# Optimization experiments

Measured on AMD Instinct MI355X. Metric: run time of the kernel, lower is better.

Reference implementation:

```python
"""Hybrid decoder trunk: DEPTH layers, each a parallel-branch token-mixing sub-layer followed by a squared-ReLU MLP sub-layer.

Token-mixing sub-layer (Griffin-style parallel merge):
  h = adaLN(RMSNorm(x), c)
  z = h @ W_in   (one combined projection; columns partitioned among the GLA heads, DSA heads,
                  DSA indexer and the two branch gates)
  y_gla = GLA(z)   chunked gated linear attention, 4 heads, output width D_MODEL
  y_dsa = DSA(z)   lightning-indexer top-k sparse attention over gathered MLA-style latent keys,
                   16 heads, T5 relative bias, output width D_MODEL
  x = x + gate1(c) * ((sigmoid(g_gla) * y_gla + sigmoid(g_dsa) * y_dsa) @ W_out)
Channel sub-layer: x = x + gate2(c) * (relu(adaLN(RMSNorm(x), c) @ W1)^2 @ W2)
Final RMSNorm.

Inputs: x (BATCH, SEQ, D_MODEL), c (BATCH, D_MODEL), per-layer weights stacked on a leading DEPTH axis,
one T5 relative-bias table (REL_BUCKETS, DSA_HEADS) shared by all layers.
Output: (BATCH, SEQ, D_MODEL).
"""
import math
import jax, jax.numpy as jnp
from jax import lax

D_MODEL = 2048
BATCH = 2
SEQ = 4096
DEPTH = 2

GLA_HEADS = 4
GLA_HEAD_K = D_MODEL // (2 * GLA_HEADS)
GLA_HEAD_V = D_MODEL // GLA_HEADS
GLA_GATE_RANK = 16
GLA_GATE_NORMALIZER = 16.0
GLA_CHUNK = 64
GLA_QK_W = GLA_HEADS * GLA_HEAD_K
GLA_V_W = GLA_HEADS * GLA_HEAD_V

DSA_HEADS = 16
DSA_HEAD_DIM = D_MODEL // DSA_HEADS
DSA_LATENT = 256
DSA_TOPK = 256
DSA_Q_BLOCK = 128
IDX_HEADS = 16
IDX_DIM = 64
DSA_Q_W = DSA_HEADS * DSA_LATENT

REL_BUCKETS = 32
REL_MAX_DIST = 128

D_FF = 4 * D_MODEL
N_MOD = 6
EPS = 1e-6

IN_SIZES = (GLA_QK_W, GLA_QK_W, GLA_V_W, GLA_GATE_RANK, GLA_V_W,
            DSA_Q_W, DSA_LATENT, IDX_HEADS * IDX_DIM, IDX_DIM, IDX_HEADS,
            D_MODEL, D_MODEL)
N_IN = sum(IN_SIZES)


def rms_norm(x, g):
    xf = x.astype(jnp.float32)
    y = xf * lax.rsqrt(jnp.mean(xf * xf, axis=-1, keepdims=True) + EPS)
    return (y * g.astype(jnp.float32)).astype(x.dtype)


def split_cols(z):
    parts, off = [], 0
    for s in IN_SIZES:
        parts.append(z[..., off:off + s])
        off += s
    return parts


def rel_bucket(dist):
    """T5 unidirectional bucket of a non-negative distance t - s (int32)."""
    max_exact = REL_BUCKETS // 2
    d = jnp.maximum(dist, 0)
    df = jnp.maximum(d, 1).astype(jnp.float32)
    large = max_exact + (jnp.log(df / max_exact) / math.log(REL_MAX_DIST / max_exact)
                         * (REL_BUCKETS - max_exact)).astype(jnp.int32)
    large = jnp.minimum(large, REL_BUCKETS - 1)
    return jnp.where(d < max_exact, d, large)


def gla_branch(q, k, v, a_low, r, w_a2, b_a, g_norm):
    """Chunked gated linear attention. q,k: (B,S,GLA_QK_W); v,r: (B,S,GLA_V_W). Returns (B,S,GLA_V_W)."""
    B, S, _ = q.shape
    H, dk, dv, C = GLA_HEADS, GLA_HEAD_K, GLA_HEAD_V, GLA_CHUNK
    n = S // C
    f32 = jnp.float32
    qf = q.reshape(B, S, H, dk).astype(f32) * (dk ** -0.5)
    kf = k.reshape(B, S, H, dk).astype(f32)
    vf = v.reshape(B, S, H, dv).astype(f32)
    g = jax.nn.log_sigmoid((a_low @ w_a2 + b_a).astype(f32)) / GLA_GATE_NORMALIZER
    g = g.reshape(B, S, H, dk)

    def to_chunks(t):
        return t.reshape(B, n, C, H, t.shape[-1]).transpose(1, 0, 3, 2, 4)

    tril = jnp.tril(jnp.ones((C, C), dtype=bool))

    def step(state, inp):
        qc, kc, vc, gc = inp
        b = jnp.cumsum(gc, axis=2)
        o_inter = jnp.einsum('bhcd,bhde->bhce', qc * jnp.exp(b), state)
        diff = b[:, :, :, None, :] - b[:, :, None, :, :]
        decay = jnp.exp(jnp.where(tril[:, :, None], diff, -jnp.inf))
        attn = jnp.sum(qc[:, :, :, None, :] * kc[:, :, None, :, :] * decay, axis=-1)
        o = o_inter + jnp.einsum('bhij,bhje->bhie', attn, vc)
        b_last = b[:, :, -1:, :]
        state = (jnp.exp(b_last[:, :, 0, :])[..., None] * state
                 + jnp.einsum('bhcd,bhce->bhde', kc * jnp.exp(b_last - b), vc))
        return state, o

    state0 = jnp.zeros((B, H, dk, dv), f32)
    _, o = lax.scan(step, state0, (to_chunks(qf), to_chunks(kf), to_chunks(vf), to_chunks(g)))
    o = o.transpose(1, 0, 3, 2, 4).reshape(B, S, H, dv)
    o = o * lax.rsqrt(jnp.mean(o * o, axis=-1, keepdims=True) + EPS) * g_norm.astype(f32)
    o = o.reshape(B, S, GLA_V_W) * jax.nn.silu(r.astype(f32))
    return o.astype(q.dtype)


def dsa_branch(q_lat, kv_lat, iq, ik, iw, kv_g, w_uv, rel_bias):
    """Indexer-selected sparse attention. q_lat: (B,S,H*L); kv_lat: (B,S,L); iq: (B,S,Hi*Di);
    ik: (B,S,Di); iw: (B,S,Hi). Returns (B,S,DSA_HEADS*DSA_HEAD_DIM)."""
    B, S, _ = q_lat.shape
    k_sel = min(DSA_TOPK, S // 4)
    nb = S // DSA_Q_BLOCK
    f32 = jnp.float32
    kv = rms_norm(kv_lat, kv_g)
    q4 = q_lat.reshape(B, S, DSA_HEADS, DSA_LATENT)
    iq4 = iq.reshape(B, S, IDX_HEADS, IDX_DIM)
    kpos = jnp.arange(S, dtype=jnp.int32)

    def blocks(t):
        return t.reshape(B, nb, DSA_Q_BLOCK, *t.shape[2:]).swapaxes(0, 1)

    def one_block(inp):
        qb, iqb, iwb, start = inp
        qpos = start + jnp.arange(DSA_Q_BLOCK, dtype=jnp.int32)
        idx_logits = jax.nn.relu(jnp.einsum('bqhd,bkd->bqhk', iqb, ik).astype(f32) * (IDX_DIM ** -0.5))
        score = jnp.einsum('bqh,bqhk->bqk', iwb.astype(f32) * (IDX_HEADS ** -0.5), idx_logits)
        score = jnp.where(kpos[None, None, :] <= qpos[None, :, None], score, -jnp.inf)
        _, idx = lax.top_k(score, k_sel)
        sel = jax.vmap(lambda kvb, ib: kvb[ib])(kv, idx)
        rel = qpos[None, :, None] - idx
        bias = jnp.moveaxis(rel_bias[rel_bucket(rel)], -1, 2)
        logits = (jnp.einsum('bqhl,bqkl->bqhk', qb, sel).astype(f32) * (DSA_LATENT ** -0.5)
                  + bias.astype(f32))
        valid = (rel >= 0)[:, :, None, :]
        probs = jax.nn.softmax(jnp.where(valid, logits, -jnp.inf), axis=-1).astype(sel.dtype)
        o_lat = jnp.einsum('bqhk,bqkl->bqhl', probs, sel)
        o = jnp.einsum('bqhl,hld->bqhd', o_lat, w_uv)
        return o.reshape(B, DSA_Q_BLOCK, DSA_HEADS * DSA_HEAD_DIM)

    starts = jnp.arange(nb, dtype=jnp.int32) * DSA_Q_BLOCK
    out = lax.map(one_block, (blocks(q4), blocks(iq4), blocks(iw), starts))
    return out.swapaxes(0, 1).reshape(B, S, DSA_HEADS * DSA_HEAD_DIM)


def setup_inputs(seed: int = 0) -> dict:
    key = jax.random.key(seed)
    ks = jax.random.split(key, 17)
    f32 = jnp.float32
    D = D_MODEL
    nrm = lambda k, shape, s: jax.random.normal(k, shape, f32) * s
    return {
        "x": nrm(ks[0], (BATCH, SEQ, D), 1.0),
        "c": nrm(ks[1], (BATCH, D), 1.0),
        "w_mod": nrm(ks[2], (DEPTH, D, N_MOD * D), 0.5 * D ** -0.5),
        "b_mod": nrm(ks[3], (DEPTH, N_MOD * D), 0.02),
        "norm1_g": 1.0 + nrm(ks[4], (DEPTH, D), 0.02),
        "w_in": nrm(ks[5], (DEPTH, D, N_IN), D ** -0.5),
        "w_gate_up": nrm(ks[6], (DEPTH, GLA_GATE_RANK, GLA_QK_W), GLA_GATE_RANK ** -0.5),
        "b_gate": nrm(ks[7], (DEPTH, GLA_QK_W), 0.1),
        "gla_norm_g": 1.0 + nrm(ks[8], (DEPTH, GLA_HEAD_V), 0.02),
        "kv_norm_g": 1.0 + nrm(ks[9], (DEPTH, DSA_LATENT), 0.02),
        "w_uv": nrm(ks[10], (DEPTH, DSA_HEADS, DSA_LATENT, DSA_HEAD_DIM), DSA_LATENT ** -0.5),
        "w_out": nrm(ks[11], (DEPTH, D, D), D ** -0.5),
        "norm2_g": 1.0 + nrm(ks[12], (DEPTH, D), 0.02),
        "w_ff1": nrm(ks[13], (DEPTH, D, D_FF), D ** -0.5),
        "w_ff2": nrm(ks[14], (DEPTH, D_FF, D), D_FF ** -0.5),
        "rel_bias": nrm(ks[15], (REL_BUCKETS, DSA_HEADS), 0.5),
        "final_g": 1.0 + nrm(ks[16], (D,), 0.02),
    }


def reference(x, c, w_mod, b_mod, norm1_g, w_in, w_gate_up, b_gate, gla_norm_g, kv_norm_g,
              w_uv, w_out, norm2_g, w_ff1, w_ff2, rel_bias, final_g):
    c_act = jax.nn.silu(c)
    for l in range(DEPTH):
        mod = c_act @ w_mod[l] + b_mod[l]
        sh1, sc1, gt1, sh2, sc2, gt2 = [m[:, None, :] for m in jnp.split(mod, N_MOD, axis=-1)]

        h = rms_norm(x, norm1_g[l]) * (1.0 + sc1) + sh1
        (q_g, k_g, v_g, a_low, r_g, q_lat, kv_lat, iq, ik, iw,
         g_gla, g_dsa) = split_cols(h @ w_in[l])
        y_gla = gla_branch(q_g, k_g, v_g, a_low, r_g, w_gate_up[l], b_gate[l], gla_norm_g[l])
        y_dsa = dsa_branch(q_lat, kv_lat, iq, ik, iw, kv_norm_g[l], w_uv[l], rel_bias)
        merged = jax.nn.sigmoid(g_gla) * y_gla + jax.nn.sigmoid(g_dsa) * y_dsa
        x = x + gt1 * (merged @ w_out[l])

        h = rms_norm(x, norm2_g[l]) * (1.0 + sc2) + sh2
        u = jnp.square(jax.nn.relu(h @ w_ff1[l]))
        x = x + gt2 * (u @ w_ff2[l])
    return rms_norm(x, final_g)
```

## Files before the change

### kernel.hip

```cpp
#include <hip/hip_runtime.h>
#include <hip/hip_cooperative_groups.h>
#include <cstdio>
#include <cstdint>
namespace cg = cooperative_groups;
#ifndef MK_SINGLE
#define MK_SINGLE 1
#endif
__device__ __forceinline__ int TIDX() { int t = threadIdx.x; asm volatile("" : "+v"(t)); return t; }
__device__ __forceinline__ int BIDX() { int t = blockIdx.x; asm volatile("" : "+s"(t)); return t; }
namespace pg8 {
#define PG8_LAS __attribute__((address_space(3)))
typedef unsigned short bf16_t;
typedef short bf16x8 __attribute__((ext_vector_type(8)));
typedef float f32x4 __attribute__((ext_vector_type(4)));
typedef unsigned u32x4 __attribute__((ext_vector_type(4)));
constexpr int BM = 256, BK = 64, HALF = 128, HTB = HALF * BK * 2  , STAGE_BYTES = 8 * HTB, NXCD = 8, WGM = 8;

__host__ __device__ __forceinline__ int lds_byte(int r, int c) { const int st = (r >> 4) * 2 + (c >> 5), rr = r & 15, cc = c & 31, ob = rr * 64 + cc * 2; return st * 1024 + (ob ^ (((ob >> 9) & 1) << 5)); }
__host__ __device__ __forceinline__ void stage_rc(int b, int& R, int& C) { const int st = b / 1024, sb = b % 1024, swz = sb ^ (((sb >> 9) & 1) << 5); R = (st >> 1) * 16 + swz / 64; C = (st & 1) * 32 + (swz % 64) / 2; }
__host__ __device__ __forceinline__ int perm32(int rho) { const int n = rho >> 4, i = rho & 15; return 8 * (i >> 2) + 4 * n + (i & 3); }

struct Unit { int pm, pn; };
struct Gemm { const bf16_t* A; const bf16_t* Bt; int M, N, K; };

// ... 80 lines not shown
            PG8_LDB(B0, 1, 0); PG8_LDB(B1, 1, 1); PG8_SCHED; PG8_LDA(At, 1, 0); PG8_STAGE(PG8_SA(0, 1), a2 + hstep, voffA);
            PG8_WAIT_V(8); PG8_WAIT_L(0); PG8_BAR; PG8_MMA(0, 0, At, B0); PG8_MMA(0, 1, At, B1); PG8_BAR; PG8_SCHED;
            PG8_LDA(At, 1, 1); PG8_STAGE(PG8_SB(1, 0), b3, voffB); PG8_STAGE(PG8_SB(1, 1), b3 + hstep, voffB); PG8_STAGE(PG8_SA(1, 0), a3, voffA);
            PG8_WAIT_V(8); PG8_WAIT_L(0); PG8_BAR; PG8_MMA(1, 0, At, B0); PG8_MMA(1, 1, At, B1); PG8_BAR; PG8_SCHED;
            } else {
            PG8_LDB(B0, 0, 0); PG8_SCHED; PG8_LDA(At, 0, 0); PG8_STAGE(PG8_SA(1, 1), a1 + hstep, voffA);
            PG8_WAIT_L(8); PG8_BAR; PG8_WAIT_L(0); PG8_MMA(0, 0, At, B0); PG8_BAR; PG8_SCHED;
            PG8_LDB(B1, 0, 1); PG8_STAGE(PG8_SB(0, 0), b2, voffB);
            PG8_BAR; PG8_WAIT_L(0); PG8_MMA(0, 1, At, B1); PG8_BAR;
            PG8_LDA(At, 0, 1); PG8_STAGE(PG8_SA(0, 0), a2, voffA);
            PG8_BAR; PG8_WAIT_L(0); PG8_MMA(1, 0, At, B0); PG8_BAR; PG8_SCHED;
            PG8_STAGE(PG8_SB(0, 1), b2 + hstep, voffB);
            PG8_WAIT_V(6); PG8_BAR; PG8_MMA(1, 1, At, B1); PG8_BAR;
            PG8_LDB(B0, 1, 0); PG8_SCHED; PG8_LDA(At, 1, 0); PG8_STAGE(PG8_SA(0, 1), a2 + hstep, voffA);
            PG8_WAIT_L(8); PG8_BAR; PG8_WAIT_L(0); PG8_MMA(0, 0, At, B0); PG8_BAR; PG8_SCHED;
            PG8_LDB(B1, 1, 1); PG8_STAGE(PG8_SB(1, 0), b3, voffB);
            PG8_BAR; PG8_WAIT_L(0); PG8_MMA(0, 1, At, B1); PG8_BAR;
            PG8_LDA(At, 1, 1); PG8_STAGE(PG8_SA(1, 0), a3, voffA);
            PG8_BAR; PG8_WAIT_L(0); PG8_MMA(1, 0, At, B0); PG8_BAR; PG8_SCHED;
            PG8_STAGE(PG8_SB(1, 1), b3 + hstep, voffB);
            PG8_WAIT_V(6); PG8_BAR; PG8_MMA(1, 1, At, B1); PG8_BAR;
            }
        }
        if constexpr (ALIGN_EPI) { if (wr == 0) PG8_BAR; }
        if constexpr (!Epi::AFTER_DRAIN) { E(acc, cur, wr, wc, fr, fq); S.done(cur); }
        if (!has_next) break;
#pragma unroll
        for (int a = 0; a < 2; ++a)
#pragma unroll
            for (int b = 0; b < 2; ++b)
#pragma unroll
                for (int m = 0; m < 4; ++m)
#pragma unroll
                    for (int n = 0; n < 2; ++n) acc[a][b][m][n] = (f32x4){0.f, 0.f, 0.f, 0.f};
        cur = nxt; cA = nA; cB = nB; ++ui;
        if constexpr (ALIGN_EPI) { if (wr == 1) PG8_BAR; }
    }
    PG8_WAIT_V(0);
    if constexpr (!ALIGN_EPI) { if (wr == 0) PG8_BAR; }
    PG8_BAR;
    if constexpr (Epi::AFTER_DRAIN) { E.fused(acc, cur, wr, wc, fr, fq, lds, wid, lane); S.done(cur); }
#undef PG8_SA
#undef PG8_SB
#undef PG8_STAGE
#undef PG8_LDA
#undef PG8_LDB
#undef PG8_MMA
#undef PG8_WAIT_V
#undef PG8_WAIT_L
#undef PG8_BAR
#undef PG8_SCHED
}
}

using pg8::bf16_t; using pg8::bf16x8; using pg8::f32x4; using pg8::u32x4;
typedef unsigned u32x2 __attribute__((ext_vector_type(2)));
typedef short s16x4 __attribute__((ext_vector_type(4)));
#define LAS __attribute__((address_space(3)))

constexpr int DM = 2048, SEQ = 4096, NT = 8192, NINP = 15872, NIN = 15712, DFF = 8192, NMOD = 12288;
constexpr int ZQ = 0, ZK = 1024, ZV = 2048, ZA = 4096, ZR = 4112, ZQL = 6160, ZKV = 10256, ZIQ = 10512, ZIK = 11536, ZIW = 11600, ZGG = 11616, ZGD = 13664;
constexpr float EPS = 1e-6f;
constexpr int LDS_BYTES = 147456;
constexpr int NPH = 23;

constexpr size_t WS_WIN = 0;
constexpr size_t WS_WOUT = WS_WIN + (size_t)NINP * DM * 2;
constexpr size_t WS_W1 = WS_WOUT + (size_t)DM * DM * 2;
constexpr size_t WS_W2 = WS_W1 + (size_t)DFF * DM * 2;
constexpr size_t WS_WUV = WS_W2 + (size_t)DFF * DM * 2;
constexpr size_t WS_MODP = WS_WUV + (size_t)16 * 128 * 256 * 2;
constexpr size_t WS_MOD = WS_MODP + (size_t)2 * 64 * 2 * NMOD * 4;
constexpr size_t WS_H = WS_MOD + (size_t)2 * 2 * NMOD * 4;
constexpr size_t WS_Z = WS_H + (size_t)NT * DM * 2;
constexpr size_t WS_QT = WS_Z + (size_t)NT * NINP * 2;
constexpr size_t WS_AM = WS_QT + (size_t)NT * 1024 * 2;
constexpr size_t WS_VT = WS_AM + (size_t)512 * 64 * 64 * 2;
constexpr size_t WS_DEC = WS_VT + (size_t)512 * 512 * 64 * 2;
constexpr size_t WS_UT = WS_DEC + (size_t)512 * 256 * 4;
constexpr size_t WS_KVN = WS_UT + (size_t)512 * 512 * 256 * 2;
constexpr size_t WS_SC = WS_KVN + (size_t)NT * 256 * 2;
constexpr size_t WS_IDX = WS_SC + (size_t)NT * 4096 * 4;
constexpr size_t WS_MRG = WS_IDX + (size_t)NT * 256 * 4;
constexpr size_t WS_END = WS_MRG + (size_t)NT * DM * 2;

struct Params {
    const float *x, *c, *w_mod, *b_mod, *norm1_g, *w_in, *w_gate_up, *b_gate, *gla_norm_g, *kv_norm_g, *w_uv, *w_out, *norm2_g, *w_ff1, *w_ff2, *rel_bias, *final_g;
    float* out; unsigned char* ws; int ph_lo, ph_hi;
};

__device__ __forceinline__ unsigned f2bf(float f) { unsigned u = __builtin_bit_cast(unsigned, f); return (u + 0x7fffu + ((u >> 16) & 1u)) >> 16; }
__device__ __forceinline__ unsigned pk2(float lo, float hi) { return f2bf(lo) | (f2bf(hi) << 16); }
__device__ __forceinline__ float bf2f(unsigned v) { return __builtin_bit_cast(float, v << 16); }
__device__ __forceinline__ float wave_sum(float v) {
#pragma unroll
    for (int o = 1; o < 64; o <<= 1) v += __shfl_xor(v, o);
    return v;
}
#define LDS_WAIT() asm volatile("s_waitcnt lgkmcnt(0)" ::: "memory")
__device__ __forceinline__ float sigmoidf_(float x) { return 1.f / (1.f + __expf(-x)); }
__device__ __forceinline__ float logsig(float x) { return fminf(x, 0.f) - log1pf(expf(-fabsf(x))); }

template <int ACT> struct EpiStoreBf16 {
    static constexpr bool PERM = true, AFTER_DRAIN = false;
    bf16_t* O; int ldc;
    __device__ __forceinline__ void operator()(const f32x4 (&acc)[2][2][4][2], const pg8::Unit& u, int wr, int wc, int fr, int fq) const {
        const int row0 = u.pm * 256 + wr * 64 + fr, col0 = u.pn * 256 + wc * 32 + 8 * fq;
#pragma unroll
        for (int ai = 0; ai < 2; ++ai)
#pragma unroll
            for (int m = 0; m < 4; ++m) { bf16_t* rowp = O + (size_t)(row0 + ai * 128 + m * 16) * ldc + col0;
#pragma unroll
                for (int bj = 0; bj < 2; ++bj) { f32x4 v0 = acc[ai][bj][m][0], v1 = acc[ai][bj][m][1];
                    if (ACT == 1) {
#pragma unroll
                        for (int e = 0; e < 4; ++e) { float a = fmaxf(v0[e], 0.f), b = fmaxf(v1[e], 0.f); v0[e] = a * a; v1[e] = b * b; } }
                    u32x4 w; w.x = pk2(v0[0], v0[1]); w.y = pk2(v0[2], v0[3]); w.z = pk2(v1[0], v1[1]); w.w = pk2(v1[2], v1[3]);
                    *(u32x4*)(rowp + bj * 128) = w; } }
    }
};
struct EpiResidual {
    static constexpr bool PERM = false, AFTER_DRAIN = false;
    const float* base; float* out; const float* gate;
    __device__ __forceinline__ void operator()(const f32x4 (&acc)[2][2][4][2], const pg8::Unit& u, int wr, int wc, int fr, int fq) const {
        const int col0 = u.pn * 256 + wc * 32 + 4 * fq; const float* gb = gate + (size_t)((u.pm * 256) >> 12) * NMOD;
#pragma unroll
        for (int ai = 0; ai < 2; ++ai)
#pragma unroll
            for (int m = 0; m < 4; ++m) { const size_t off = (size_t)(u.pm * 256 + ai * 128 + wr * 64 + m * 16 + fr) * DM;
#pragma unroll
                for (int bj = 0; bj < 2; ++bj)
#pragma unroll
                    for (int n = 0; n < 2; ++n) { const int c = col0 + bj * 128 + n * 16; const f32x4 gv = *(const f32x4*)(gb + c), bs = *(const f32x4*)(base + off + c);
                        *(f32x4*)(out + off + c) = bs + gv * acc[ai][bj][m][n]; } }
    }
};

__device__ __forceinline__ void transpose_item(const float* __restrict__ W, int K, int N, bf16_t* __restrict__ WT, float* scr, int item, int lane) {
    const int nblk = N / 32, kb = item / nblk, nb = item % nblk, k0 = 64 * kb, n0 = 32 * nb;
#pragma unroll 8
    for (int i = 0; i < 32; ++i) { const int kk = 2 * i + (lane >> 5); scr[kk * 33 + (lane & 31)] = W[(size_t)(k0 + kk) * N + n0 + (lane & 31)]; }
    LDS_WAIT();
    const int c = lane & 7;
#pragma unroll
    for (int j = 0; j < 4; ++j) { const int n = (lane >> 3) + 8 * j; const float* s = scr + (8 * c) * 33 + n;
        u32x4 o; o.x = pk2(s[0 * 33], s[1 * 33]); o.y = pk2(s[2 * 33], s[3 * 33]); o.z = pk2(s[4 * 33], s[5 * 33]); o.w = pk2(s[6 * 33], s[7 * 33]);
        *(u32x4*)(WT + (size_t)(n0 + n) * K + k0 + 8 * c) = o; }
    LDS_WAIT();
}
__device__ __forceinline__ void phase_convert(const Params& p, int l, unsigned char* smem) {
    const int tid = TIDX(), lane = tid & 63, wave = tid >> 6;
    float* scr = (float*)(smem + 16384 + wave * 8448);
    const int gw = BIDX() * 8 + wave, NGW = gridDim.x * 8;
    bf16_t* WinT = (bf16_t*)(p.ws + WS_WIN); bf16_t* WoutT = (bf16_t*)(p.ws + WS_WOUT); bf16_t* W1T = (bf16_t*)(p.ws + WS_W1); bf16_t* W2T = (bf16_t*)(p.ws + WS_W2); bf16_t* WuvT = (bf16_t*)(p.ws + WS_WUV);
    constexpr int I_IN = 32 * (NIN / 32), I_OUT = 32 * 64, I_1 = 32 * 256, I_2 = 128 * 64, I_UV = 16 * 16;
    constexpr int NITEMS = I_IN + I_OUT + I_1 + I_2 + I_UV;
    for (int it = gw; it < NITEMS; it += NGW) {
        int r = it;
        if (r < I_IN) { transpose_item(p.w_in + (size_t)l * DM * NIN, DM, NIN, WinT, scr, r, lane); continue; } r -= I_IN;
        if (r < I_OUT) { transpose_item(p.w_out + (size_t)l * DM * DM, DM, DM, WoutT, scr, r, lane); continue; } r -= I_OUT;
        if (r < I_1) { transpose_item(p.w_ff1 + (size_t)l * DM * DFF, DM, DFF, W1T, scr, r, lane); continue; } r -= I_1;
        if (r < I_2) { transpose_item(p.w_ff2 + (size_t)l * DFF * DM, DFF, DM, W2T, scr, r, lane); continue; } r -= I_2;
        { const int hh = r >> 4, ri = r & 15; transpose_item(p.w_uv + ((size_t)l * 16 + hh) * 256 * 128, 256, 128, WuvT + (size_t)hh * 128 * 256, scr, ri, lane); }
    }
    const int gt = BIDX() * 512 + tid, NGT = gridDim.x * 512;
    for (int i = gt; i < (NINP - NIN) * DM / 8; i += NGT) *(u32x4*)(WinT + (size_t)NIN * DM + (size_t)i * 8) = (u32x4){0u, 0u, 0u, 0u};
}
__device__ __forceinline__ void phase_modp(const Params& p, unsigned char* smem) {
    const int tid = TIDX(), lane = tid & 63, wave = tid >> 6;
    float* ca = (float*)smem;
    for (int i = tid; i < 2 * DM; i += 512) { const float v = p.c[i]; ca[i] = v / (1.f + expf(-v)); }
    __syncthreads();
    float* MODP = (float*)(p.ws + WS_MODP);
    const int gw = BIDX() * 8 + wave, NGW = gridDim.x * 8;
    for (int u = gw; u < 2 * 48 * 64; u += NGW) {
        const int l = u / (48 * 64), r = u % (48 * 64), cgp = r >> 6, kc = r & 63;
        const float* W = p.w_mod + (size_t)l * DM * NMOD + (size_t)(kc * 32) * NMOD + cgp * 256 + lane * 4;
        f32x4 a0 = {0.f, 0.f, 0.f, 0.f}, a1 = {0.f, 0.f, 0.f, 0.f};
#pragma unroll 8
        for (int rr = 0; rr < 32; ++rr) { const f32x4 w = *(const f32x4*)(W + (size_t)rr * NMOD); const float c0 = ca[kc * 32 + rr], c1 = ca[DM + kc * 32 + rr]; a0 += c0 * w; a1 += c1 * w; }
        float* o = MODP + ((size_t)(l * 64 + kc) * 2) * NMOD + cgp * 256 + lane * 4;
        *(f32x4*)o = a0; *(f32x4*)(o + NMOD) = a1;
    }
}
__device__ __forceinline__ void phase_modreduce(const Params& p) {
    const int gt = BIDX() * 512 + TIDX();
    const float* MODP = (const float*)(p.ws + WS_MODP); float* MOD = (float*)(p.ws + WS_MOD);
    for (int i = gt; i < 2 * 2 * NMOD; i += gridDim.x * 512) {
        const int l = i / (2 * NMOD), b = (i / NMOD) & 1, j = i % NMOD;
        float s = p.b_mod[l * NMOD + j];
        for (int kc = 0; kc < 64; ++kc) s += MODP[((size_t)(l * 64 + kc) * 2 + b) * NMOD + j];
        MOD[i] = s;
    }
}

__device__ __forceinline__ void phase_norm(const float* X, const float* g, const float* sh, const float* sc, bf16_t* H) {
    const int lane = TIDX() & 63, wave = TIDX() >> 6;
    const int NGW = gridDim.x * 8;
    for (int row = BIDX() * 8 + wave; row < NT; row += 2 * NGW) {
        const int row2 = row + NGW < NT ? row + NGW : row;
        f32x4 v[2][8]; float ss[2] = {0.f, 0.f};
#pragma unroll
        for (int q = 0; q < 2; ++q) { const float* xr = X + (size_t)(q ? row2 : row) * DM + lane * 4;
#pragma unroll
            for (int j = 0; j < 8; ++j) v[q][j] = *(const f32x4*)(xr + j * 256); }
#pragma unroll
        for (int q = 0; q < 2; ++q)
#pragma unroll
            for (int j = 0; j < 8; ++j) ss[q] += (v[q][j][0] * v[q][j][0] + v[q][j][1] * v[q][j][1]) + (v[q][j][2] * v[q][j][2] + v[q][j][3] * v[q][j][3]);
#pragma unroll
        for (int q = 0; q < 2; ++q) { const int rr = q ? row2 : row; const int b = rr >> 12; const float rstd = rsqrtf(wave_sum(ss[q]) * (1.f / DM) + EPS);
#pragma unroll
            for (int j = 0; j < 8; ++j) { const int c = j * 256 + lane * 4; const f32x4 gv = *(const f32x4*)(g + c), sv = *(const f32x4*)(sc + (size_t)b * NMOD + c), hv = *(const f32x4*)(sh + (size_t)b * NMOD + c);
                const f32x4 o = (v[q][j] * rstd * gv) * (1.f + sv) + hv; u32x2 w; w.x = pk2(o[0], o[1]); w.y = pk2(o[2], o[3]);
                *(u32x2*)(H + (size_t)rr * DM + c) = w; } }
    }
}
__device__ __forceinline__ void phase_final(const float* X, const float* g, float* out) {
    const int lane = TIDX() & 63, wave = TIDX() >> 6;
    for (int row = BIDX() * 8 + wave; row < NT; row += gridDim.x * 8) {
        const float* xr = X + (size_t)row * DM + lane * 4;
        f32x4 v[8]; float ss = 0.f;
#pragma unroll
        for (int j = 0; j < 8; ++j) { v[j] = *(const f32x4*)(xr + j * 256); ss += (v[j][0] * v[j][0] + v[j][1] * v[j][1]) + (v[j][2] * v[j][2] + v[j][3] * v[j][3]); }
        const float rstd = rsqrtf(wave_sum(ss) * (1.f / DM) + EPS);
#pragma unroll
        for (int j = 0; j < 8; ++j) { const int c = j * 256 + lane * 4; const f32x4 gv = *(const f32x4*)(g + c); *(f32x4*)(out + (size_t)row * DM + c) = v[j] * rstd * gv; }
    }
}

#define MFMA16(a, b, c) __builtin_amdgcn_mfma_f32_16x16x32_bf16((a), (b), (c), 0, 0, 0)
__device__ __forceinline__ float logsig_fast(float x) { return fminf(x, 0.f) - __logf(1.f + __expf(-fabsf(x))); }
__device__ __forceinline__ void gla1_unit(const Params& p, int l, int u, unsigned char* smem) {
    const int tid = TIDX(), lane = tid & 63, wave = tid >> 6, fr = lane & 15, fq = lane >> 4;
    const int b = u >> 8, c = (u >> 2) & 63, h = u & 3, t0 = b * SEQ + c * 64;
    const bf16_t* Z = (const bf16_t*)(p.ws + WS_Z);
    float* AL = (float*)smem;
    float* TOT = (float*)(smem + 4096);
    bf16_t* KST = (bf16_t*)(smem + 6144);
    bf16_t* QS = (bf16_t*)(smem + 43008);
    bf16_t* KI = (bf16_t*)(smem + 76800);
    bf16_t* VT = (bf16_t*)(smem + 43008);
    bf16_t* QT = (bf16_t*)(p.ws + WS_QT) + ((size_t)(b * 4 + h) * SEQ + c * 64) * 256; bf16_t* AM = (bf16_t*)(p.ws + WS_AM); bf16_t* VTG = (bf16_t*)(p.ws + WS_VT) + (size_t)u * 32768; float* DEC = (float*)(p.ws + WS_DEC); bf16_t* UT = (bf16_t*)(p.ws + WS_UT);
    for (int i = tid; i < 1024; i += 512) AL[i] = bf2f(Z[(size_t)(t0 + (i >> 4)) * NINP + ZA + (i & 15)]);
#pragma unroll
    for (int k = 0; k < 4; ++k) { const int i = tid + 512 * k, row = i >> 5, ch = i & 31; const bf16_t* zr = Z + (size_t)(t0 + row) * NINP + h * 256 + ch * 8;
        *(u32x4*)(QS + row * 264 + ch * 8) = *(const u32x4*)(zr + ZQ); *(u32x4*)(KI + row * 264 + ch * 8) = *(const u32x4*)(zr + ZK); }
    const int d = tid & 255, half = tid >> 8;
    float w[16];
#pragma unroll
    for (int r = 0; r < 16; ++r) w[r] = p.w_gate_up[((size_t)l * 16 + r) * 1024 + h * 256 + d];
    const float bias = p.b_gate[l * 1024 + h * 256 + d];
    __syncthreads();
    float g[32];
    {   float sum = 0.f;
#pragma unroll
        for (int pl = 0; pl < 32; ++pl) { const int pos = half * 32 + pl; float x = bias;
#pragma unroll
            for (int r = 0; r < 16; ++r) x += AL[pos * 16 + r] * w[r];
            g[pl] = logsig_fast(x) * (1.f / 16.f); sum += g[pl]; }
        TOT[half * 256 + d] = sum; }
    __syncthreads();
    {   const float blast = TOT[d] + TOT[256 + d], eb = __expf(blast); float run = half ? TOT[d] : 0.f;
#pragma unroll
        for (int p8 = 0; p8 < 4; ++p8) { unsigned ks[8];
#pragma unroll
            for (int e = 0; e < 8; ++e) { const int pl = p8 * 8 + e, pos = half * 32 + pl;
                run += g[pl];
                const float er = __expf(run), ier = __builtin_amdgcn_rcpf(er);
                const float qv = bf2f(QS[pos * 264 + d]), kv = bf2f(KI[pos * 264 + d]);
                QS[pos * 264 + d] = (bf16_t)f2bf(qv * 0.0625f * er);
                KI[pos * 264 + d] = (bf16_t)f2bf(kv * ier);
                ks[e] = f2bf(kv * (eb * ier)); }
            u32x4 o; o.x = ks[0] | (ks[1] << 16); o.y = ks[2] | (ks[3] << 16); o.z = ks[4] | (ks[5] << 16); o.w = ks[6] | (ks[7] << 16);
            *(u32x4*)(KST + d * 72 + half * 32 + p8 * 8) = o; }
        if (half == 0) DEC[u * 256 + d] = eb; }
    __syncthreads();
#pragma unroll
    for (int k = 0; k < 4; ++k) { const int i = tid + 512 * k, row = i >> 5, ch = i & 31; *(u32x4*)(QT + row * 256 + ch * 8) = *(const u32x4*)(QS + row * 264 + ch * 8); }
#pragma unroll
    for (int tt = 0; tt < 2; ++tt) { const int id = wave * 2 + tt, it = id >> 2, jt = id & 3; f32x4 acc = {0.f, 0.f, 0.f, 0.f};
        if (jt <= it) {
#pragma unroll
            for (int s = 0; s < 8; ++s) { const bf16x8 a = *(const bf16x8*)(QS + (it * 16 + fr) * 264 + 32 * s + 8 * fq), bb = *(const bf16x8*)(KI + (jt * 16 + fr) * 264 + 32 * s + 8 * fq);
                acc = MFMA16(a, bb, acc); } }
#pragma unroll
        for (int r = 0; r < 4; ++r) { const int i = it * 16 + 4 * fq + r, j = jt * 16 + fr; AM[(size_t)u * 4096 + i * 64 + j] = (bf16_t)f2bf(j <= i ? acc[r] : 0.f); } }
    __syncthreads();
    {   u32x4 vr[8];
#pragma unroll
        for (int it = 0; it < 8; ++it) vr[it] = *(const u32x4*)(Z + (size_t)(t0 + lane) * NINP + ZV + h * 512 + (wave * 8 + it) * 8);
#pragma unroll
        for (int it = 0; it < 8; ++it) { const int dv0 = (wave * 8 + it) * 8;
#pragma unroll
            for (int e = 0; e < 4; ++e) { VT[(dv0 + 2 * e) * 72 + lane] = (bf16_t)(vr[it][e] & 0xffffu); VT[(dv0 + 2 * e + 1) * 72 + lane] = (bf16_t)(vr[it][e] >> 16); } } }
    __syncthreads();
#pragma unroll
    for (int k = 0; k < 8; ++k) { const int i = tid + 512 * k, dv = i >> 3, pc = i & 7; *(u32x4*)(VTG + dv * 64 + pc * 8) = *(const u32x4*)(VT + dv * 72 + pc * 8); }
    {   bf16x8 bfr[4][2];
#pragma unroll
        for (int nt = 0; nt < 4; ++nt)
#pragma unroll
            for (int s = 0; s < 2; ++s) bfr[nt][s] = *(const bf16x8*)(VT + (wave * 64 + nt * 16 + fr) * 72 + 32 * s + 8 * fq);
#pragma unroll 4
        for (int mt = 0; mt < 16; ++mt) { const bf16x8 a0 = *(const bf16x8*)(KST + (mt * 16 + fr) * 72 + 8 * fq), a1 = *(const bf16x8*)(KST + (mt * 16 + fr) * 72 + 32 + 8 * fq);
#pragma unroll
            for (int nt = 0; nt < 4; ++nt) { f32x4 acc = {0.f, 0.f, 0.f, 0.f}; acc = MFMA16(a0, bfr[nt][0], acc); acc = MFMA16(a1, bfr[nt][1], acc);
                u32x2 o; o.x = pk2(acc[0], acc[1]); o.y = pk2(acc[2], acc[3]);
                *(u32x2*)(UT + (size_t)u * 131072 + (size_t)(wave * 64 + nt * 16 + fr) * 256 + mt * 16 + 4 * fq) = o; } } }
    __syncthreads();
}

// ... 205 lines not shown
            const int k2 = ch >> 1; const int cur = k2 == 0 ? idxr[0] : (k2 == 1 ? idxr[1] : (k2 == 2 ? idxr[2] : idxr[3]));
            const int myidx = __shfl(cur, (ch & 1) * 32 + (lane & 31));
            LDS_WAIT();
#pragma unroll
            for (int r = 0; r < 16; ++r) *(u32x4*)(kvl + (2 * r + (lane >> 5)) * 528 + (lane & 31) * 16) = pre[r];
            if (ch + 1 < nch) { const int k3 = (ch + 1) >> 1; const int nxt = k3 == 0 ? idxr[0] : (k3 == 1 ? idxr[1] : (k3 == 2 ? idxr[2] : idxr[3]));
#pragma unroll
                for (int r = 0; r < 16; ++r) { int ridx = __shfl(nxt, ((ch + 1) & 1) * 32 + 2 * r + (lane >> 5)); ridx = ridx < 0 ? 0 : ridx; pre[r] = *(const u32x4*)(KVN + (bbase + ridx) * 256 + (lane & 31) * 8); } }
            LDS_WAIT();
            f32x4 s0 = {0.f, 0.f, 0.f, 0.f}, s1 = {0.f, 0.f, 0.f, 0.f};
#pragma unroll
            for (int s = 0; s < 8; ++s) { const bf16x8 a0 = *(const bf16x8*)(kvl + fr * 528 + (4 * s + fq) * 16), a1 = *(const bf16x8*)(kvl + (16 + fr) * 528 + (4 * s + fq) * 16);
                s0 = MFMA16(a0, qf[s], s0); s1 = MFMA16(a1, qf[s], s1); }
            float lg0[4], lg1[4]; float cmax = -__builtin_inff();
#pragma unroll
            for (int r = 0; r < 4; ++r) { const int i0 = __shfl(myidx, 4 * fq + r), i1 = __shfl(myidx, 16 + 4 * fq + r);
                lg0[r] = i0 >= 0 ? s0[r] * 0.0625f + BT[rel_bucket(tb - i0) * 16 + fr] : -__builtin_inff();
                lg1[r] = i1 >= 0 ? s1[r] * 0.0625f + BT[rel_bucket(tb - i1) * 16 + fr] : -__builtin_inff();
                cmax = fmaxf(cmax, fmaxf(lg0[r], lg1[r])); }
            cmax = fmaxf(cmax, __shfl_xor(cmax, 16)); cmax = fmaxf(cmax, __shfl_xor(cmax, 32));
            const float m_new = fmaxf(m_run, cmax), alpha = __expf(m_run - m_new);
            float ps = 0.f; float pp[8];
#pragma unroll
            for (int r = 0; r < 4; ++r) { pp[r] = __expf(lg0[r] - m_new); pp[4 + r] = __expf(lg1[r] - m_new); ps += pp[r] + pp[4 + r]; }
            l_run = l_run * alpha + ps; m_run = m_new;
            u32x4 pw; pw.x = pk2(pp[0], pp[1]); pw.y = pk2(pp[2], pp[3]); pw.z = pk2(pp[4], pp[5]); pw.w = pk2(pp[6], pp[7]);
            const bf16x8 pb = __builtin_bit_cast(bf16x8, pw);
#pragma unroll
            for (int c = 0; c < 16; ++c) {
                const s16x4 v0 = tr_read(kvl + (4 * fq + q4) * 528 + 32 * c + 8 * p4), v1 = tr_read(kvl + (16 + 4 * fq + q4) * 528 + 32 * c + 8 * p4);
                bf16x8 af; af[0] = v0[0]; af[1] = v0[1]; af[2] = v0[2]; af[3] = v0[3]; af[4] = v1[0]; af[5] = v1[1]; af[6] = v1[2]; af[7] = v1[3];
                O[c] = MFMA16(af, pb, O[c] * alpha); }
        }
        float lt = l_run; lt += __shfl_xor(lt, 16); lt += __shfl_xor(lt, 32);
        const float inv = 1.f / lt;
#pragma unroll
        for (int c = 0; c < 16; ++c) { u32x2 o; o.x = pk2(O[c][0] * inv, O[c][1] * inv); o.y = pk2(O[c][2] * inv, O[c][3] * inv);
            *(u32x2*)(OLAT + (size_t)t * 4096 + fr * 256 + 16 * c + 4 * fq) = o; }
    }
}
__device__ __forceinline__ void upproj_unit(const Params& p, int u) {
    const int lane = TIDX() & 63, wave = TIDX() >> 6, fr = lane & 15, fq = lane >> 4;
    const int tt = u >> 4, hh = u & 15;
    const bf16_t* Z = (const bf16_t*)(p.ws + WS_Z); const bf16_t* OLAT = (const bf16_t*)(p.ws + WS_SC); const bf16_t* WuvT = (const bf16_t*)(p.ws + WS_WUV) + (size_t)hh * 128 * 256; bf16_t* MRG = (bf16_t*)(p.ws + WS_MRG);
    const size_t t = (size_t)tt * 128 + wave * 16 + fr;
    bf16x8 of[8];
#pragma unroll
    for (int s = 0; s < 8; ++s) of[s] = *(const bf16x8*)(OLAT + t * 4096 + hh * 256 + 32 * s + 8 * fq);
    u32x2 gr[8], mr[8];
#pragma unroll
    for (int j = 0; j < 8; ++j) { const int col = hh * 128 + 16 * j + 4 * fq; gr[j] = *(const u32x2*)(Z + t * NINP + ZGD + col); mr[j] = *(const u32x2*)(MRG + t * DM + col); }
    f32x4 acc[8];
#pragma unroll
    for (int j = 0; j < 8; ++j) { acc[j] = (f32x4){0.f, 0.f, 0.f, 0.f};
#pragma unroll
        for (int s = 0; s < 8; ++s) { const bf16x8 wf = *(const bf16x8*)(WuvT + (size_t)(16 * j + fr) * 256 + 32 * s + 8 * fq); acc[j] = MFMA16(wf, of[s], acc[j]); } }
#pragma unroll
    for (int j = 0; j < 8; ++j) { const int col = hh * 128 + 16 * j + 4 * fq;
        const float o0 = bf2f(mr[j].x & 0xffffu) + sigmoidf_(bf2f(gr[j].x & 0xffffu)) * acc[j][0], o1 = bf2f(mr[j].x >> 16) + sigmoidf_(bf2f(gr[j].x >> 16)) * acc[j][1];
        const float o2 = bf2f(mr[j].y & 0xffffu) + sigmoidf_(bf2f(gr[j].y & 0xffffu)) * acc[j][2], o3 = bf2f(mr[j].y >> 16) + sigmoidf_(bf2f(gr[j].y >> 16)) * acc[j][3];
        u32x2 o; o.x = pk2(o0, o1); o.y = pk2(o2, o3); *(u32x2*)(MRG + t * DM + col) = o; }
}

__device__ __forceinline__ void gemm_store(unsigned char* smem, const bf16_t* A, const bf16_t* Bt, int N, int K, bf16_t* O, int act) {
    pg8::Gemm g; g.A = A; g.Bt = Bt; g.M = NT; g.N = N; g.K = K;
    pg8::StaticOrder S; S.init(NT, N, (int)gridDim.x, (int)BIDX());
    if (act) { EpiStoreBf16<1> E; E.O = O; E.ldc = N; pg8::gemm_phase<EpiStoreBf16<1>, pg8::StaticOrder, true, true>((PG8_LAS unsigned char*)smem, g, S, E); }
    else { EpiStoreBf16<0> E; E.O = O; E.ldc = N; pg8::gemm_phase<EpiStoreBf16<0>, pg8::StaticOrder, true, true>((PG8_LAS unsigned char*)smem, g, S, E); }
}
__device__ __forceinline__ void gemm_resid(unsigned char* smem, const bf16_t* A, const bf16_t* Bt, int K, const float* base, float* out, const float* gate) {
    pg8::Gemm g; g.A = A; g.Bt = Bt; g.M = NT; g.N = DM; g.K = K;
    pg8::StaticOrder S; S.init(NT, DM, (int)gridDim.x, (int)BIDX());
    EpiResidual E; E.base = base; E.out = out; E.gate = gate;
    pg8::gemm_phase<EpiResidual, pg8::StaticOrder, true, true>((PG8_LAS unsigned char*)smem, g, S, E);
}

#ifndef PROBE_REP
#define PROBE_REP 0
#endif
#define NREP(bit) (1 + ((PROBE_REP >> (bit)) & 1))
__global__ void __launch_bounds__(512) mega(Params p) {
    extern __shared__ __attribute__((aligned(16))) unsigned char smem[];
    cg::grid_group grid = cg::this_grid();
    const float* MOD = (const float*)(p.ws + WS_MOD);
    bf16_t* H = (bf16_t*)(p.ws + WS_H); bf16_t* Zb = (bf16_t*)(p.ws + WS_Z); bf16_t* MRG = (bf16_t*)(p.ws + WS_MRG); bf16_t* HID = (bf16_t*)(p.ws + WS_UT);
    const bf16_t* WinT = (const bf16_t*)(p.ws + WS_WIN); const bf16_t* WoutT = (const bf16_t*)(p.ws + WS_WOUT); const bf16_t* W1T = (const bf16_t*)(p.ws + WS_W1); const bf16_t* W2T = (const bf16_t*)(p.ws + WS_W2);
    for (int ph = p.ph_lo; ph < p.ph_hi; ++ph) {
        if (ph == 0) { for (int rep = 0; rep < NREP(8); ++rep) { phase_modp(p, smem); phase_convert(p, 0, smem); } }
        else if (ph == 1) phase_modreduce(p);
        else if (ph == NPH - 1) phase_final(p.out, p.final_g, p.out);
        else {
            const int l = (ph - 2) / 10, s = (ph - 2) % 10; const float* mod = MOD + (size_t)l * 2 * NMOD;
            if (s == 0) { if (l == 1) phase_convert(p, 1, smem); for (int rep = 0; rep < NREP(7); ++rep) phase_norm(l == 0 ? p.x : p.out, p.norm1_g + l * DM, mod + 0, mod + 2048, H); }
            else if (s == 1) { for (int rep = 0; rep < NREP(0); ++rep) gemm_store(smem, H, WinT, NINP, DM, Zb, 0); }
            else if (s == 2) { for (int rep = 0; rep < NREP(2); ++rep) for (int u = BIDX(); u < 512; u += gridDim.x) gla1_unit(p, l, u, smem); for (int rep = 0; rep < NREP(3); ++rep) { phase_kvnorm(p, l); for (int u = BIDX(); u < 1056; u += gridDim.x) score_unit(p, u); } }
            else if (s == 3) { phase_gla_scan(p); for (int rep = 0; rep < NREP(4); ++rep) phase_topk(p); }
            else if (s == 4) { for (int rep = 0; rep < NREP(5); ++rep) for (int u = BIDX(); u < 512; u += gridDim.x) gla3_unit(p, l, u, smem); for (int rep = 0; rep < NREP(6); ++rep) { __syncthreads(); phase_attn(p, smem); } }
            else if (s == 5) { for (int u = BIDX(); u < 1024; u += gridDim.x) upproj_unit(p, u); }
            else if (s == 6) gemm_resid(smem, MRG, WoutT, DM, l == 0 ? p.x : p.out, p.out, mod + 4096);
            else if (s == 7) phase_norm(p.out, p.norm2_g + l * DM, mod + 6144, mod + 8192, H);
            else if (s == 8) { for (int rep = 0; rep < NREP(1); ++rep) gemm_store(smem, H, W1T, DFF, DM, HID, 1); }
            else gemm_resid(smem, HID, W2T, DFF, p.out, p.out, mod + 10240);
        }
        if (ph + 1 < p.ph_hi) grid.sync();
    }
}

extern "C" void kernel_launch(void* const* d_in, const int* in_sizes, int n_in, void* d_out, int out_size, void* d_ws, size_t ws_size, hipStream_t stream) {
    static int grid = 0;
    if (grid == 0) {
        if (n_in != 17 || out_size != NT * DM || ws_size < WS_END) { fprintf(stderr, "kernel_launch: unexpected shapes (n_in %d out %d ws %zu need %zu)\n", n_in, out_size, ws_size, (size_t)WS_END); grid = -1; return; }
        if (hipFuncSetAttribute((const void*)mega, hipFuncAttributeMaxDynamicSharedMemorySize, LDS_BYTES) != hipSuccess) { fprintf(stderr, "kernel_launch: hipFuncSetAttribute failed\n"); grid = -1; return; }
        int dev = 0, cus = 0, per_cu = 0;
        hipGetDevice(&dev); hipDeviceGetAttribute(&cus, hipDeviceAttributeMultiprocessorCount, dev);
        hipOccupancyMaxActiveBlocksPerMultiprocessor(&per_cu, (const void*)mega, 512, LDS_BYTES);
        if (per_cu < 1) { fprintf(stderr, "kernel_launch: occupancy query says %d blocks per CU\n", per_cu); }
        (void)hipGetLastError();
        grid = cus > 0 ? cus : 256;
    }
    if (grid < 0) return;
    Params p{};
    const float** pp = (const float**)&p;
    for (int i = 0; i < 17; ++i) pp[i] = (const float*)d_in[i];
    p.out = (float*)d_out; p.ws = (unsigned char*)d_ws;
#if MK_SINGLE
    p.ph_lo = 0; p.ph_hi = NPH;
    void* args[] = {&p};
    hipError_t e = hipLaunchCooperativeKernel((const void*)mega, dim3(grid), dim3(512), args, LDS_BYTES, stream);
    if (e != hipSuccess) fprintf(stderr, "cooperative launch failed: %s (grid %d)\n", hipGetErrorString(e), grid);
#else
    for (int ph = 0; ph < NPH; ++ph) { p.ph_lo = ph; p.ph_hi = ph + 1; hipLaunchKernelGGL(mega, dim3(grid), dim3(512), LDS_BYTES, stream, p); }
#endif
}
```

Baseline: 4.102 ms.

## Replace cooperative grid sync with hierarchical per-XCD atomic barrier

```diff
diff --git a/kernel.hip b/kernel.hip
--- a/kernel.hip
+++ b/kernel.hip
@@ -186,7 +186,8 @@
 constexpr size_t WS_SC = WS_KVN + (size_t)NT * 256 * 2;
 constexpr size_t WS_IDX = WS_SC + (size_t)NT * 4096 * 4;
 constexpr size_t WS_MRG = WS_IDX + (size_t)NT * 256 * 4;
-constexpr size_t WS_END = WS_MRG + (size_t)NT * DM * 2;
+constexpr size_t WS_BAR = WS_MRG + (size_t)NT * DM * 2;
+constexpr size_t WS_END = WS_BAR;
 
 struct Params {
     const float *x, *c, *w_mod, *b_mod, *norm1_g, *w_in, *w_gate_up, *b_gate, *gla_norm_g, *kv_norm_g, *w_uv, *w_out, *norm2_g, *w_ff1, *w_ff2, *rel_bias, *final_g;
@@ -332,6 +333,77 @@
         for (int j = 0; j < 8; ++j) { const int c = j * 256 + lane * 4; const f32x4 gv = *(const f32x4*)(g + c); *(f32x4*)(out + (size_t)row * DM + c) = v[j] * rstd * gv; }
     }
 }
+#include <cstdlib>
+#include <vector>
+
+#define XB_TMO      128
+#define XB_XCNT(j)  (256  + 64 * (j))
+#define XB_XSUB(j)  (1280 + 64 * (j))
+#define XB_XGEN(j)  (2304 + 64 * (j))
+#define XB_TOP      3328
+#define XB_TOPGEN   3392
+#define XCD_BAR_WORDS 3456
+#define XB_SPIN_CAP (1u << 18)
+
+
+__device__ __forceinline__ unsigned xb_ld(unsigned* p)              { return __hip_atomic_load(p, __ATOMIC_RELAXED, __HIP_MEMORY_SCOPE_AGENT); }
+__device__ __forceinline__ unsigned xb_add(unsigned* p, unsigned v) { return __hip_atomic_fetch_add(p, v, __ATOMIC_RELAXED, __HIP_MEMORY_SCOPE_AGENT); }
+__device__ __forceinline__ unsigned xb_xcc_id() { return (unsigned)__builtin_amdgcn_s_getreg((3 << 11) | 20) & 0xFu; }
+#define XB_SPIN(cond, bar) do { unsigned _sp = 0; while (cond) { __builtin_amdgcn_s_sleep(1); \
+    if ((++_sp & 255u) == 0u) { if (xb_ld(&(bar)[XB_TMO])) break; if (_sp > XB_SPIN_CAP) { atomicAdd(&(bar)[XB_TMO], 1u); break; } } } } while (0)
+
+struct XcdBarrier {
+    unsigned* bar; unsigned x;
+    volatile LAS unsigned* st;
+};
+
+__device__ __forceinline__ XcdBarrier xcd_barrier_post(unsigned* bar, volatile LAS unsigned* st) {
+    XcdBarrier b; b.bar = bar; b.x = xb_xcc_id(); b.st = st;
+    if (threadIdx.x == 0) (void)xb_add(&bar[XB_XCNT(b.x)], 1u);
+    return b;
+}
+__device__ __forceinline__ void xcd_barrier_complete(unsigned* bar, unsigned x, unsigned& nloc, unsigned& nx) {
+    const unsigned G = gridDim.x * gridDim.y * gridDim.z;
+    unsigned sum, cnt, mine, sp = 0u;
+    for (;;) {
+        sum = 0u; cnt = 0u; mine = 0u;
+#pragma unroll
+        for (unsigned j = 0; j < 16; ++j) { const unsigned c = xb_ld(&bar[XB_XCNT(j)]); sum += c; cnt += (c > 0u) ? 1u : 0u; mine = (j == x) ? c : mine; }
+        if (sum == G) break;
+        __builtin_amdgcn_s_sleep(1);
+        if ((++sp & 255u) == 0u) { if (xb_ld(&bar[XB_TMO])) break; if (sp > XB_SPIN_CAP) { atomicAdd(&bar[XB_TMO], 1u); break; } }
+    }
+    nloc = mine > 0u ? mine : 1u; nx = cnt > 0u ? cnt : 1u;
+}
+
+__device__ __forceinline__ void xcd_barrier(const XcdBarrier& b) {
+    asm volatile("s_waitcnt vmcnt(0)" ::: "memory");
+    __syncthreads();
+    if (threadIdx.x == 0) {
+        unsigned* bar = b.bar;
+        __builtin_amdgcn_s_waitcnt(0);
+        unsigned nloc = b.st[0], nx = b.st[1];
+        if (nloc == 0u) { xcd_barrier_complete(bar, b.x, nloc, nx); b.st[0] = nloc; b.st[1] = nx; }
+        const unsigned old = xb_add(&bar[XB_XSUB(b.x)], 1u);
+        const unsigned gen = old / nloc;
+        if (old + 1u == (gen + 1u) * nloc) {
+            __builtin_amdgcn_fence(__ATOMIC_RELEASE, "agent");
+            asm volatile("s_waitcnt vmcnt(0)" ::: "memory");
+            const unsigned og = xb_add(&bar[XB_TOP], 1u);
+            const unsigned tg = og / nx;
+            if (og + 1u == (tg + 1u) * nx) xb_add(&bar[XB_TOPGEN], 1u);
+            else XB_SPIN(xb_ld(&bar[XB_TOPGEN]) == tg, bar);
+            __builtin_amdgcn_fence(__ATOMIC_ACQUIRE, "agent");
+            xb_add(&bar[XB_XGEN(b.x)], 1u);
+            asm volatile("s_waitcnt vmcnt(0)" ::: "memory");
+        } else {
+            XB_SPIN(xb_ld(&bar[XB_XGEN(b.x)]) == gen, bar);
+            __builtin_amdgcn_fence(__ATOMIC_ACQUIRE, "agent");
+            asm volatile("s_waitcnt vmcnt(0)" ::: "memory");
+        }
+    }
+    __syncthreads();
+}
 
 #define MFMA16(a, b, c) __builtin_amdgcn_mfma_f32_16x16x32_bf16((a), (b), (c), 0, 0, 0)
 __device__ __forceinline__ float logsig_fast(float x) { return fminf(x, 0.f) - __logf(1.f + __expf(-fabsf(x))); }
@@ -703,6 +775,10 @@
 __global__ void __launch_bounds__(512) mega(Params p) {
     extern __shared__ __attribute__((aligned(16))) unsigned char smem[];
     cg::grid_group grid = cg::this_grid();
+    volatile LAS unsigned* xst = (volatile LAS unsigned*)((LAS unsigned char*)smem + LDS_BYTES - 16);
+    if (threadIdx.x == 0) { xst[0] = 0u; xst[1] = 0u; }
+    __syncthreads();
+    const XcdBarrier xb = xcd_barrier_post((unsigned*)(p.ws + WS_BAR), xst);
     const float* MOD = (const float*)(p.ws + WS_MOD);
     bf16_t* H = (bf16_t*)(p.ws + WS_H); bf16_t* Zb = (bf16_t*)(p.ws + WS_Z); bf16_t* MRG = (bf16_t*)(p.ws + WS_MRG); bf16_t* HID = (bf16_t*)(p.ws + WS_UT);
     const bf16_t* WinT = (const bf16_t*)(p.ws + WS_WIN); const bf16_t* WoutT = (const bf16_t*)(p.ws + WS_WOUT); const bf16_t* W1T = (const bf16_t*)(p.ws + WS_W1); const bf16_t* W2T = (const bf16_t*)(p.ws + WS_W2);
@@ -723,14 +799,14 @@
             else if (s == 8) { for (int rep = 0; rep < NREP(1); ++rep) gemm_store(smem, H, W1T, DFF, DM, HID, 1); }
             else gemm_resid(smem, HID, W2T, DFF, p.out, p.out, mod + 10240);
         }
-        if (ph + 1 < p.ph_hi) grid.sync();
+        if (ph + 1 < p.ph_hi) { if (ph == 0) grid.sync(); else xcd_barrier(xb); }
     }
 }
 
 extern "C" void kernel_launch(void* const* d_in, const int* in_sizes, int n_in, void* d_out, int out_size, void* d_ws, size_t ws_size, hipStream_t stream) {
     static int grid = 0;
     if (grid == 0) {
-        if (n_in != 17 || out_size != NT * DM || ws_size < WS_END) { fprintf(stderr, "kernel_launch: unexpected shapes (n_in %d out %d ws %zu need %zu)\n", n_in, out_size, ws_size, (size_t)WS_END); grid = -1; return; }
+        if (n_in != 17 || out_size != NT * DM || ws_size < WS_END + 16384) { fprintf(stderr, "kernel_launch: unexpected shapes (n_in %d out %d ws %zu need %zu)\n", n_in, out_size, ws_size, (size_t)WS_END); grid = -1; return; }
         if (hipFuncSetAttribute((const void*)mega, hipFuncAttributeMaxDynamicSharedMemorySize, LDS_BYTES) != hipSuccess) { fprintf(stderr, "kernel_launch: hipFuncSetAttribute failed\n"); grid = -1; return; }
         int dev = 0, cus = 0, per_cu = 0;
         hipGetDevice(&dev); hipDeviceGetAttribute(&cus, hipDeviceAttributeMultiprocessorCount, dev);
@@ -740,6 +816,7 @@
         grid = cus > 0 ? cus : 256;
     }
     if (grid < 0) return;
+    if (hipMemsetAsync((unsigned char*)d_ws + WS_BAR, 0, XCD_BAR_WORDS * 4, stream) != hipSuccess) { fprintf(stderr, "kernel_launch: memset failed\n"); return; }
     Params p{};
     const float** pp = (const float**)&p;
     for (int i = 0; i < 17; ++i) pp[i] = (const float*)d_in[i];
```

Result: faster. 3.748 ms (-8.6%).
